# Kernel tuning notes

Hardware: AMD Instinct MI355X
Metric: run time of the kernel (lower is better)

## Reference

```python
"""Hybrid chunk-streaming encoder trunk: one inference step for two request groups that share weights.

Layers alternate two token mixers (layer i uses mixer i mod 2):
  even layers: short gated convolution mixer  y = W_out( B * causal_dwconv3( C * h ) ), [B|C|h] = x W_in
  odd layers : forgetting attention (FoX), 16 heads x 64, logits q.k/sqrt(d) + sum_{s<j<=t} log f_j,
               log f_j = log_sigmoid(x_j w_f + b_f) per head, per-frame causal, no other positional code.
Every layer: pre-RMSNorm token mixer + residual, pre-RMSNorm squared-ReLU MLP (4*D) + residual.
One final RMSNorm.

Inputs:
  x_prompt   (BATCH, SEQ, D_MODEL)          first SEQ frames of BATCH new streams (positions 0..SEQ-1)
  x_sample   (DEC_BATCH, DEC_SEQ, D_MODEL)  next frames of DEC_BATCH running streams (positions PAST_LEN..)
  state_conv (N_CONV, DEC_BATCH, CONV_WIDTH-1, D_MODEL)   last 2 conv-input rows (C*h) per conv layer
  cache_k    (N_FOX, DEC_BATCH, PAST_LEN, N_HEADS, HEAD_DIM)
  cache_v    (N_FOX, DEC_BATCH, PAST_LEN, N_HEADS, HEAD_DIM)
  cache_logf (N_FOX, DEC_BATCH, PAST_LEN, N_HEADS)          log forget value of each cached row
  weights (see setup_inputs).

Returns the tuple
  (y_prompt   (BATCH, SEQ, D_MODEL),
   y_sample   (DEC_BATCH, DEC_SEQ, D_MODEL),
   p_conv     (N_CONV, BATCH, CONV_WIDTH-1, D_MODEL)     conv state left by the prompt frames,
   p_k        (N_FOX, BATCH, SEQ, N_HEADS, HEAD_DIM)     K rows of the prompt frames,
   p_v        (N_FOX, BATCH, SEQ, N_HEADS, HEAD_DIM)     V rows of the prompt frames,
   p_logf     (N_FOX, BATCH, SEQ, N_HEADS)               log-forget rows of the prompt frames,
   s_conv     (N_CONV, DEC_BATCH, CONV_WIDTH-1, D_MODEL) updated conv state of the sample streams,
   s_k        (N_FOX, DEC_BATCH, DEC_SEQ, N_HEADS, HEAD_DIM) new K rows,
   s_v        (N_FOX, DEC_BATCH, DEC_SEQ, N_HEADS, HEAD_DIM) new V rows,
   s_logf     (N_FOX, DEC_BATCH, DEC_SEQ, N_HEADS)           new log-forget rows)
"""
import jax, jax.numpy as jnp
from jax import lax

D_MODEL = 1024
BATCH = 1
SEQ = 16384
DEPTH = 4
DEC_BATCH = 8
DEC_SEQ = 32
PAST_LEN = 2048

N_MIXERS = 2
N_CONV = (DEPTH + 1) // 2
N_FOX = DEPTH // 2
CONV_WIDTH = 3
N_HEADS = 16
HEAD_DIM = D_MODEL // N_HEADS
D_FF = 4 * D_MODEL
Q_BLOCK = 128
EPS = 1e-5
NEG = -1e30
FORGET_BIAS_CENTER = 2.0


def rmsnorm(x, g):
    xf = x.astype(jnp.float32)
    r = lax.rsqrt(jnp.mean(xf * xf, axis=-1, keepdims=True) + EPS)
    return (xf * r * g.astype(jnp.float32)).astype(x.dtype)


def conv_mixer(x, past, w_in, w_conv, w_out):
    T = x.shape[1]
    bch = x @ w_in
    b, c, h = jnp.split(bch, 3, axis=-1)
    u = c * h
    up = jnp.concatenate([past.astype(u.dtype), u], axis=1)
    conv = sum(w_conv[j] * up[:, j:j + T] for j in range(CONV_WIDTH))
    y = (b * conv) @ w_out
    return y, up[:, -(CONV_WIDTH - 1):]


def fox_project(x, w_in, b_f):
    N, T, _ = x.shape
    z = x @ w_in
    q = z[..., :D_MODEL].reshape(N, T, N_HEADS, HEAD_DIM) * (HEAD_DIM ** -0.5)
    k = z[..., D_MODEL:2 * D_MODEL].reshape(N, T, N_HEADS, HEAD_DIM)
    v = z[..., 2 * D_MODEL:3 * D_MODEL].reshape(N, T, N_HEADS, HEAD_DIM)
    logf = jax.nn.log_sigmoid((z[..., 3 * D_MODEL:] + b_f).astype(jnp.float32))
    return q, k, v, logf


def fox_prompt_attn(q, k, v, logf):
    B, S, H, Dh = q.shape
    nb = S // Q_BLOCK
    c = jnp.cumsum(logf.astype(jnp.float32), axis=1)
    c_k = c.transpose(0, 2, 1)
    kpos = jnp.arange(S)
    qb = q.reshape(B, nb, Q_BLOCK, H, Dh).transpose(1, 0, 2, 3, 4)
    cb = c.reshape(B, nb, Q_BLOCK, H).transpose(1, 0, 3, 2)

    def block(args):
        qi, ci, i = args
        qpos = i * Q_BLOCK + jnp.arange(Q_BLOCK)
        s = jnp.einsum('bqhd,bkhd->bhqk', qi, k, preferred_element_type=jnp.float32)
        s = s + ci[..., None] - c_k[:, :, None, :]
        s = jnp.where(kpos[None, :] <= qpos[:, None], s, NEG)
        p = jax.nn.softmax(s, axis=-1)
        return jnp.einsum('bhqk,bkhd->bqhd', p.astype(v.dtype), v)

    out = lax.map(block, (qb, cb, jnp.arange(nb)))
    return out.transpose(1, 0, 2, 3, 4).reshape(B, S, H * Dh)


def fox_sample_attn(q, k_all, v_all, logf_all, past_len):
    N, T, H, Dh = q.shape
    L = k_all.shape[1]
    c = jnp.cumsum(logf_all.astype(jnp.float32), axis=1).transpose(0, 2, 1)
    c_q = c[:, :, past_len:]
    s = jnp.einsum('bqhd,bkhd->bhqk', q, k_all, preferred_element_type=jnp.float32)
    s = s + c_q[..., None] - c[:, :, None, :]
    qpos = past_len + jnp.arange(T)
    kpos = jnp.arange(L)
    s = jnp.where(kpos[None, :] <= qpos[:, None], s, NEG)
    p = jax.nn.softmax(s, axis=-1)
    out = jnp.einsum('bhqk,bkhd->bqhd', p.astype(v_all.dtype), v_all)
    return out.reshape(N, T, H * Dh)


def trunk(x, conv_past, fox_past, norm_mix, norm_mlp, norm_final, conv_w_in, conv_w, conv_w_out,
          fox_w_in, fox_b_f, fox_w_out, mlp_w1, mlp_w2):
    conv_states, ks, vs, lfs = [], [], [], []
    for i in range(DEPTH):
        j = i // N_MIXERS
        h = rmsnorm(x, norm_mix[i])
        if i % N_MIXERS == 0:
            y, st = conv_mixer(h, conv_past[j], conv_w_in[j], conv_w[j], conv_w_out[j])
            conv_states.append(st)
        else:
            q, k, v, logf = fox_project(h, fox_w_in[j], fox_b_f[j])
            if fox_past is None:
                o = fox_prompt_attn(q, k, v, logf)
            else:
                ck, cv, cl = fox_past
                k_all = jnp.concatenate([ck[j].astype(k.dtype), k], axis=1)
                v_all = jnp.concatenate([cv[j].astype(v.dtype), v], axis=1)
                l_all = jnp.concatenate([cl[j].astype(jnp.float32), logf], axis=1)
                o = fox_sample_attn(q, k_all, v_all, l_all, ck.shape[2])
            y = o @ fox_w_out[j]
            ks.append(k)
            vs.append(v)
            lfs.append(logf)
        x = x + y
        h = rmsnorm(x, norm_mlp[i])
        x = x + jnp.square(jax.nn.relu(h @ mlp_w1[i])) @ mlp_w2[i]
    x = rmsnorm(x, norm_final)
    return x, jnp.stack(conv_states), jnp.stack(ks), jnp.stack(vs), jnp.stack(lfs)


def setup_inputs(seed: int = 0) -> dict:
    key = jax.random.key(seed)
    ks = jax.random.split(key, 20)
    f32 = jnp.float32
    nrm = lambda k, shape, scale: jax.random.normal(k, shape, f32) * scale
    d = D_MODEL
    return {
        "x_prompt": nrm(ks[0], (BATCH, SEQ, d), 1.0),
        "x_sample": nrm(ks[1], (DEC_BATCH, DEC_SEQ, d), 1.0),
        "state_conv": nrm(ks[2], (N_CONV, DEC_BATCH, CONV_WIDTH - 1, d), 1.0),
        "cache_k": nrm(ks[3], (N_FOX, DEC_BATCH, PAST_LEN, N_HEADS, HEAD_DIM), 1.0),
        "cache_v": nrm(ks[4], (N_FOX, DEC_BATCH, PAST_LEN, N_HEADS, HEAD_DIM), 1.0),
        "cache_logf": jax.nn.log_sigmoid(FORGET_BIAS_CENTER + nrm(ks[5], (N_FOX, DEC_BATCH, PAST_LEN, N_HEADS), 1.0)),
        "norm_mix": 1.0 + nrm(ks[6], (DEPTH, d), 0.02),
        "norm_mlp": 1.0 + nrm(ks[7], (DEPTH, d), 0.02),
        "norm_final": 1.0 + nrm(ks[8], (d,), 0.02),
        "conv_w_in": nrm(ks[9], (N_CONV, d, 3 * d), d ** -0.5),
        "conv_w": nrm(ks[10], (N_CONV, CONV_WIDTH, d), CONV_WIDTH ** -0.5),
        "conv_w_out": nrm(ks[11], (N_CONV, d, d), d ** -0.5),
        "fox_w_in": nrm(ks[12], (N_FOX, d, 3 * d + N_HEADS), d ** -0.5),
        "fox_b_f": FORGET_BIAS_CENTER + nrm(ks[13], (N_FOX, N_HEADS), 0.5),
        "fox_w_out": nrm(ks[14], (N_FOX, d, d), d ** -0.5),
        "mlp_w1": nrm(ks[15], (DEPTH, d, D_FF), d ** -0.5),
        "mlp_w2": nrm(ks[16], (DEPTH, D_FF, d), D_FF ** -0.5),
    }


def reference(x_prompt, x_sample, state_conv, cache_k, cache_v, cache_logf, norm_mix, norm_mlp,
              norm_final, conv_w_in, conv_w, conv_w_out, fox_w_in, fox_b_f, fox_w_out, mlp_w1, mlp_w2):
    weights = (norm_mix, norm_mlp, norm_final, conv_w_in, conv_w, conv_w_out,
               fox_w_in, fox_b_f, fox_w_out, mlp_w1, mlp_w2)
    zero_conv = jnp.zeros((N_CONV, x_prompt.shape[0], CONV_WIDTH - 1, D_MODEL), x_prompt.dtype)
    y_prompt, p_conv, p_k, p_v, p_logf = trunk(x_prompt, zero_conv, None, *weights)
    y_sample, s_conv, s_k, s_v, s_logf = trunk(x_sample, state_conv, (cache_k, cache_v, cache_logf), *weights)
    return (y_prompt, y_sample, p_conv, p_k, p_v, p_logf, s_conv, s_k, s_v, s_logf)
```

## Files before the change

kernel.hip:

```cpp
#include <hip/hip_runtime.h>
#include <hip/hip_cooperative_groups.h>
#include <cstdio>
#include <cstdint>
namespace cg = cooperative_groups;
#ifndef REPEAT_KIND
#define REPEAT_KIND -1
#endif
#ifndef MULTI_LAUNCH
#define MULTI_LAUNCH 0
#endif
constexpr int D = 1024, SEQ = 16384, NSB = 8, TS = 32, PAST = 2048, MS = NSB * TS, M = SEQ + MS, FF = 4096, NH = 16;
constexpr int HLD = 4096 + 64;
constexpr int LSP = 2112;
constexpr int KVROWS = SEQ + NSB * LSP;
constexpr float EPS = 1e-5f;
constexpr float LOG2E = 1.4426950408889634f;
constexpr float QC2 = 0.125f * 1.4426950408889634f;
namespace pg8 {
#define PG8_LAS __attribute__((address_space(3)))
typedef unsigned short bf16_t;
typedef short bf16x8 __attribute__((ext_vector_type(8)));
typedef float f32x4 __attribute__((ext_vector_type(4)));
typedef unsigned u32x4 __attribute__((ext_vector_type(4)));
constexpr int BM = 256, BK = 64, HALF = 128, HTB = HALF * BK * 2  , STAGE_BYTES = 8 * HTB, NXCD = 8, WGM = 8;

__host__ __device__ __forceinline__ int lds_byte(int r, int c) { const int st = (r >> 4) * 2 + (c >> 5), rr = r & 15, cc = c & 31, ob = rr * 64 + cc * 2; return st * 1024 + (ob ^ (((ob >> 9) & 1) << 5)); }
__host__ __device__ __forceinline__ void stage_rc(int b, int& R, int& C) { const int st = b / 1024, sb = b % 1024, swz = sb ^ (((sb >> 9) & 1) << 5); R = (st >> 1) * 16 + swz / 64; C = (st & 1) * 32 + (swz % 64) / 2; }
__host__ __device__ __forceinline__ int perm32(int rho) { const int n = rho >> 4, i = rho & 15; return 8 * (i >> 2) + 4 * n + (i & 3); }

struct Unit { int pm, pn; };
struct Gemm { const bf16_t* A; const bf16_t* Bt; int M, N, K, lda, ldb; };

struct StaticOrder {
    int nM, nN, nwg, G, c;
    __host__ __device__ void init(int M, int N, int G_, int c_) { nM = M / BM; nN = N / BM; nwg = nM * nN; G = G_; c = c_; }
    __host__ __device__ bool next(int i, Unit& u) const {
        const long L = (long)i * G + c; if (L >= nwg) return false;
        int wgid = (int)L; { const int q = nwg / NXCD, r = nwg % NXCD, xcd = wgid % NXCD, off = wgid / NXCD; wgid = (xcd < r ? xcd * (q + 1) : r * (q + 1) + (xcd - r) * q) + off; }
        const int nig = WGM * nN, gid = wgid / nig, fm = gid * WGM, gsz = (nM - fm) < WGM ? (nM - fm) : WGM;
        u.pm = fm + ((wgid % nig) % gsz); u.pn = (wgid % nig) / gsz; return true;
    }
    __device__ __forceinline__ void a_ready(const Unit&) const {}
    __device__ __forceinline__ void done(const Unit&) const {}
};
__device__ __forceinline__ unsigned cvt_pk_bf16(float lo, float hi) { unsigned r; asm volatile("v_cvt_pk_bf16_f32 %0, %1, %2" : "=v"(r) : "v"(lo), "v"(hi)); return r; }
typedef float f32x2 __attribute__((ext_vector_type(2)));
struct EpiG {
    static constexpr bool PERM = true, AFTER_DRAIN = false;
    int mode;
    bf16_t* O; int ldc;
    const float* rpart_in;
    float* Xf; bf16_t* Xb; float* rpart_out;
    bf16_t *Qb, *Kb, *Vb; float *outKp, *outVp, *outKs, *outVs; unsigned* qkm;
    const PG8_LAS float* rl; int pm0;
    const float* XinP;
    __device__ __forceinline__ void operator()(const f32x4 (&acc)[2][2][4][2], const Unit& u, int wr, int wc, int fr, int fq) const {
        const int rowb = u.pm * BM + wr * 64 + fr;
        const int colb = u.pn * BM + wc * 32 + 8 * fq;
        if (mode == 2) {
#pragma unroll
            for (int ai = 0; ai < 2; ++ai) {
#pragma unroll
                for (int mp = 0; mp < 2; ++mp) {
                f32x4 pre[2][2][2];
#pragma unroll
                for (int mm = 0; mm < 2; ++mm) { const float* xi = XinP + (size_t)(rowb + ai * HALF + (2 * mp + mm) * 16) * 1024 + colb;
#pragma unroll
                    for (int bj = 0; bj < 2; ++bj) { pre[mm][bj][0] = *(const f32x4*)(xi + bj * HALF); pre[mm][bj][1] = *(const f32x4*)(xi + bj * HALF + 4); } }
                asm volatile("" : "+v"(pre[0][0][0]), "+v"(pre[0][0][1]), "+v"(pre[0][1][0]), "+v"(pre[0][1][1]), "+v"(pre[1][0][0]), "+v"(pre[1][0][1]), "+v"(pre[1][1][0]), "+v"(pre[1][1][1]));
#pragma unroll
                for (int mm = 0; mm < 2; ++mm) { const int m = 2 * mp + mm;
                    const int row = rowb + ai * HALF + m * 16;
                    float* xp = Xf + (size_t)row * 1024 + colb; bf16_t* bp = Xb + (size_t)row * 1024 + colb; float ss = 0.f;
#pragma unroll
                    for (int bj = 0; bj < 2; ++bj) {
                        f32x4 x0 = pre[mm][bj][0], x1 = pre[mm][bj][1];
                        x0 += acc[ai][bj][m][0]; x1 += acc[ai][bj][m][1];
                        *(f32x4*)(xp + bj * HALF) = x0; *(f32x4*)(xp + bj * HALF + 4) = x1;
                        ss += (x0[0] * x0[0] + x0[1] * x0[1]) + (x0[2] * x0[2] + x0[3] * x0[3]) + (x1[0] * x1[0] + x1[1] * x1[1]) + (x1[2] * x1[2] + x1[3] * x1[3]);
                        u32x4 w; w.x = cvt_pk_bf16(x0[0], x0[1]); w.y = cvt_pk_bf16(x0[2], x0[3]); w.z = cvt_pk_bf16(x1[0], x1[1]); w.w = cvt_pk_bf16(x1[2], x1[3]);
                        *(u32x4*)(bp + bj * HALF) = w;
                    }
                    ss += __shfl_xor(ss, 16); ss += __shfl_xor(ss, 32);
                    if (fq == 0) rpart_out[(size_t)row * 16 + u.pn * 4 + wc] = ss;
                }
                }
            }
            return;
        }
        float rinv[2][4];
        if (u.pm == pm0) {
#pragma unroll
            for (int ai = 0; ai < 2; ++ai)
#pragma unroll
                for (int m = 0; m < 4; ++m) rinv[ai][m] = rl[wr * 64 + fr + ai * HALF + m * 16];
        } else
#pragma unroll
        for (int ai = 0; ai < 2; ++ai)
#pragma unroll
            for (int m = 0; m < 4; ++m) {
                const f32x4* rp = (const f32x4*)(rpart_in + (size_t)(rowb + ai * HALF + m * 16) * 16);
                const f32x4 a = rp[0], b = rp[1], c = rp[2], d = rp[3];
                const float s = ((a[0] + a[1]) + (a[2] + a[3])) + ((b[0] + b[1]) + (b[2] + b[3])) + ((c[0] + c[1]) + (c[2] + c[3])) + ((d[0] + d[1]) + (d[2] + d[3]));
                rinv[ai][m] = 1.0f / sqrtf(s * (1.0f / 1024.0f) + 1e-5f);
            }
        if (mode == 0 || mode == 3) {
#pragma unroll
            for (int ai = 0; ai < 2; ++ai)
#pragma unroll
                for (int m = 0; m < 4; ++m) {
                    bf16_t* rowp = O + (size_t)(rowb + ai * HALF + m * 16) * ldc + colb; const float r = rinv[ai][m];
#pragma unroll
                    for (int bj = 0; bj < 2; ++bj) {
                        f32x4 v0 = acc[ai][bj][m][0] * r, v1 = acc[ai][bj][m][1] * r;
                        if (mode == 3) {
#pragma unroll
                            for (int e = 0; e < 4; ++e) { const float a0 = fmaxf(v0[e], 0.f), a1 = fmaxf(v1[e], 0.f); v0[e] = a0 * a0; v1[e] = a1 * a1; }
                        }
                        u32x4 w; w.x = cvt_pk_bf16(v0[0], v0[1]); w.y = cvt_pk_bf16(v0[2], v0[3]); w.z = cvt_pk_bf16(v1[0], v1[1]); w.w = cvt_pk_bf16(v1[2], v1[3]);
                        *(u32x4*)(rowp + bj * HALF) = w;
                    }
                }
            return;
        }
        const int t = u.pn >> 2; const int colq = (u.pn & 3) * BM + wc * 32 + 8 * fq;
        const bool samp = (u.pm >= 64);
        float mx[2] = {0.f, 0.f};
#pragma unroll
        for (int ai = 0; ai < 2; ++ai)
#pragma unroll
            for (int m = 0; m < 4; ++m) {
                const int row = rowb + ai * HALF + m * 16; const float r = rinv[ai][m];
                const int sr = row - 16384;
                const size_t kvrow = samp ? (size_t)(16384 + (sr >> 5) * 2112 + 2048 + (sr & 31)) : (size_t)row;
#pragma unroll
                for (int bj = 0; bj < 2; ++bj) {
                    f32x4 v0 = acc[ai][bj][m][0] * r, v1 = acc[ai][bj][m][1] * r;
                    if (t < 2) {
                        float s = (v0[0] * v0[0] + v0[1] * v0[1]) + (v0[2] * v0[2] + v0[3] * v0[3]) + (v1[0] * v1[0] + v1[1] * v1[1]) + (v1[2] * v1[2] + v1[3] * v1[3]);
                        s += __shfl_xor(s, 16); s += __shfl_xor(s, 32); mx[bj] = fmaxf(mx[bj], s);
                    }
                    if (t == 0) {
                        v0 = v0 * 0.18033688011112042f; v1 = v1 * 0.18033688011112042f;
                        u32x4 w; w.x = cvt_pk_bf16(v0[0], v0[1]); w.y = cvt_pk_bf16(v0[2], v0[3]); w.z = cvt_pk_bf16(v1[0], v1[1]); w.w = cvt_pk_bf16(v1[2], v1[3]);
                        *(u32x4*)(Qb + (size_t)row * 1024 + colq + bj * HALF) = w;
                    } else {
                        u32x4 w; w.x = cvt_pk_bf16(v0[0], v0[1]); w.y = cvt_pk_bf16(v0[2], v0[3]); w.z = cvt_pk_bf16(v1[0], v1[1]); w.w = cvt_pk_bf16(v1[2], v1[3]);
                        bf16_t* kb = (t == 1 ? Kb : Vb) + kvrow * 1024 + colq + bj * HALF;
                        *(u32x4*)kb = w;
                        float* ob = samp ? ((t == 1 ? outKs : outVs) + (size_t)sr * 1024) : ((t == 1 ? outKp : outVp) + (size_t)row * 1024);
                        ob += colq + bj * HALF;
                        *(f32x4*)ob = v0; *(f32x4*)(ob + 4) = v1;
                    }
                }
            }
        if (t < 2) {
#pragma unroll
            for (int bj = 0; bj < 2; ++bj) {
                float v = mx[bj];
                v = fmaxf(v, __shfl_xor(v, 1)); v = fmaxf(v, __shfl_xor(v, 2)); v = fmaxf(v, __shfl_xor(v, 4)); v = fmaxf(v, __shfl_xor(v, 8));
                const int head = (u.pn & 3) * 4 + bj * 2 + (wc >> 1);
                if ((threadIdx.x & 63) == 0) atomicMax(qkm + t * 32 + head * 2 + (wc & 1), __float_as_uint(v));
            }
        }
    }
};
template <class Epi, class Sched, bool ALIGN_EPI = false, bool SP2 = false>
__device__ __forceinline__ void gemm_phase(PG8_LAS unsigned char* lds, const Gemm g, const Sched& S, const Epi& E) {
// ... 270 lines not shown
#pragma unroll
                for (int r = 0; r < 16; ++r) { const int kv = kq + (r & 3) + 8 * (r >> 2); if (kv > qpos) p0v[r] = -INFINITY; if (kv + 32 > qpos) p1v[r] = -INFINITY; }
            }
            float rm, rm2;
            { float a_ = __builtin_fmaxf(__builtin_fmaxf(p0v[0], p0v[1]), p1v[0]), b_ = __builtin_fmaxf(__builtin_fmaxf(p0v[2], p0v[3]), p1v[1]); a_ = __builtin_fmaxf(__builtin_fmaxf(a_, p1v[2]), p1v[3]);
#pragma unroll
              for (int r = 4; r < 16; r += 4) { a_ = __builtin_fmaxf(__builtin_fmaxf(a_, p0v[r]), p0v[r + 1]); b_ = __builtin_fmaxf(__builtin_fmaxf(b_, p0v[r + 2]), p0v[r + 3]); a_ = __builtin_fmaxf(__builtin_fmaxf(a_, p1v[r]), p1v[r + 1]); b_ = __builtin_fmaxf(__builtin_fmaxf(b_, p1v[r + 2]), p1v[r + 3]); }
              rm = __builtin_fmaxf(a_, b_); rm2 = rm; (void)rm2; }
            { auto rr = __builtin_amdgcn_permlane32_swap(__float_as_uint(rm), __float_as_uint(rm), false, false); rm = fmaxf(__uint_as_float(rr[0]), __uint_as_float(rr[1])); }
            if (t == tl_w) {
                mhat = rm;
                { float mm = mhat; mm = fminf(mm, __shfl_xor(mm, 1)); mm = fminf(mm, __shfl_xor(mm, 2)); mm = fminf(mm, __shfl_xor(mm, 4)); mm = fminf(mm, __shfl_xor(mm, 8)); mm = fminf(mm, __shfl_xor(mm, 16)); mmin = mm; }
#pragma unroll
                for (int r = 0; r < 16; ++r) { p0v[r] -= rm; p1v[r] -= rm; }
            } else if (__any(rm > 4.0f)) {
                const float dl = fmaxf(rm, 0.f); mhat += dl;
                { float mm = mhat; mm = fminf(mm, __shfl_xor(mm, 1)); mm = fminf(mm, __shfl_xor(mm, 2)); mm = fminf(mm, __shfl_xor(mm, 4)); mm = fminf(mm, __shfl_xor(mm, 8)); mm = fminf(mm, __shfl_xor(mm, 16)); mmin = mm; }
#pragma unroll
                for (int r = 0; r < 16; ++r) { p0v[r] -= dl; p1v[r] -= dl; }
                const float f = __builtin_amdgcn_exp2f(-dl); l_reg *= f;
                if (hi == 0) wsf[r32] = f;
                asm volatile("s_waitcnt lgkmcnt(0)" ::: "memory");
#pragma unroll
                for (int r = 0; r < 16; ++r) { const float fr_ = wsf[crow(r, hi)]; o[0][r] *= fr_; o[1][r] *= fr_; }
                asm volatile("s_waitcnt lgkmcnt(0)" ::: "memory");
            }
            float sacc = 0.f;
#pragma unroll
            for (int r = 0; r < 16; ++r) { p0v[r] = __builtin_amdgcn_exp2f(p0v[r]); p1v[r] = __builtin_amdgcn_exp2f(p1v[r]); sacc += p0v[r] + p1v[r]; }
            l_reg += sacc;
            VFrag vf; pv_reads<0>(vf, vb0 + sl * 8192); pv_reads<1>(vf, vb0 + sl * 8192);
            u32x4 pw0, pw1, pw2, pw3;
            pw0 = (u32x4){pk2(p0v[0], p0v[1]), pk2(p0v[2], p0v[3]), pk2(p0v[4], p0v[5]), pk2(p0v[6], p0v[7])};
            pw1 = (u32x4){pk2(p0v[8], p0v[9]), pk2(p0v[10], p0v[11]), pk2(p0v[12], p0v[13]), pk2(p0v[14], p0v[15])};
            pw2 = (u32x4){pk2(p1v[0], p1v[1]), pk2(p1v[2], p1v[3]), pk2(p1v[4], p1v[5]), pk2(p1v[6], p1v[7])};
            pw3 = (u32x4){pk2(p1v[8], p1v[9]), pk2(p1v[10], p1v[11]), pk2(p1v[12], p1v[13]), pk2(p1v[14], p1v[15])};
            pv_mfma(o, vf, __builtin_bit_cast(bf16x8, pw0), __builtin_bit_cast(bf16x8, pw1), __builtin_bit_cast(bf16x8, pw2), __builtin_bit_cast(bf16x8, pw3));
        }
    }
#undef ISSUE
    if (active) {
        { auto rr = __builtin_amdgcn_permlane32_swap(__float_as_uint(l_reg), __float_as_uint(l_reg), false, false); l_reg = __uint_as_float(rr[0]) + __uint_as_float(rr[1]); }
        if (hi == 0) wsf[32 + r32] = l_reg;
        asm volatile("s_waitcnt lgkmcnt(0)" ::: "memory");
        float rli[16];
#pragma unroll
        for (int r = 0; r < 16; ++r) rli[r] = __builtin_amdgcn_rcpf(wsf[32 + crow(r, hi)]);
        LAS bf16_t* stg = (LAS bf16_t*)(sh + A_OST + wave * 4096);
#pragma unroll
        for (int r = 0; r < 16; ++r) { const int orow = crow(r, hi);
#pragma unroll
            for (int d0 = 0; d0 < 2; ++d0) stg[orow * 64 + d0 * 32 + r32] = (bf16_t)(pk2(o[d0][r] * rli[r], 0.f) & 0xffffu); }
        asm volatile("s_waitcnt lgkmcnt(0)" ::: "memory");
        bf16_t* Ow = Ob + (qrow0 + wave * 32) * D + h * 64;
#pragma unroll
        for (int i = 0; i < 4; ++i) { const int row = i * 8 + (lane >> 3), ch = lane & 7; const u32x4 v = *(const LAS u32x4*)(stg + row * 64 + ch * 8); *(u32x4*)(Ow + (long)row * D + ch * 8) = v; }
    }
    asm volatile("s_waitcnt lgkmcnt(0)\n\ts_barrier" ::: "memory");
}

__device__ __forceinline__ void transpose_item(const float* W, int K, int N, int ldw, const float* g, bf16_t* WT, LAS float* scr, int item, int lane, int ldo = 0) {
    if (ldo == 0) ldo = K;
    const int nblk = N / 32, kb = item / nblk, nb = item % nblk, k0 = 64 * kb, n0 = 32 * nb;
    float tv[32];
#pragma unroll
    for (int i = 0; i < 32; ++i) tv[i] = W[(size_t)(k0 + 2 * i + (lane >> 5)) * ldw + n0 + (lane & 31)];
#pragma unroll
    for (int i = 0; i < 32; ++i) scr[(2 * i + (lane >> 5)) * 33 + (lane & 31)] = tv[i];
    asm volatile("s_waitcnt lgkmcnt(0)" ::: "memory");
    const int c = lane & 7;
    float gv[8];
#pragma unroll
    for (int e = 0; e < 8; ++e) gv[e] = g ? g[k0 + 8 * c + e] : 1.0f;
#pragma unroll
    for (int j = 0; j < 4; ++j) { const int n = (lane >> 3) + 8 * j; const LAS float* s = scr + (8 * c) * 33 + n;
        u32x4 o; o.x = pk2(s[0 * 33] * gv[0], s[1 * 33] * gv[1]); o.y = pk2(s[2 * 33] * gv[2], s[3 * 33] * gv[3]); o.z = pk2(s[4 * 33] * gv[4], s[5 * 33] * gv[5]); o.w = pk2(s[6 * 33] * gv[6], s[7 * 33] * gv[7]);
        *(u32x4*)(WT + (size_t)(n0 + n) * ldo + k0 + 8 * c) = o; }
    asm volatile("s_waitcnt lgkmcnt(0)" ::: "memory");
}


__device__ __forceinline__ void epi_small(const pg8::EpiG& E, int row, int col, f32x4 v, int lane, float r, const float* xinS) {
    if (E.mode == 2) {
        float* xp = E.Xf + (size_t)row * 1024 + col; f32x4 x = *(const f32x4*)(xinS + (size_t)(row - SEQ) * 1024 + col); x += v; *(f32x4*)xp = x;
        u32x2 w; w.x = pk2(x[0], x[1]); w.y = pk2(x[2], x[3]); *(u32x2*)(E.Xb + (size_t)row * 1024 + col) = w;
        float ss = (x[0] * x[0] + x[1] * x[1]) + (x[2] * x[2] + x[3] * x[3]);
        ss += __shfl_xor(ss, 1); ss += __shfl_xor(ss, 2); ss += __shfl_xor(ss, 4); ss += __shfl_xor(ss, 8);
        if ((lane & 15) == 0) E.rpart_out[(size_t)row * 16 + (col >> 6)] = ss;
        return;
    }
    v = v * r;
    if (E.mode == 0 || E.mode == 3) {
        if (E.mode == 3) {
#pragma unroll
            for (int e = 0; e < 4; ++e) { const float a0 = fmaxf(v[e], 0.f); v[e] = a0 * a0; } }
        u32x2 w; w.x = pk2(v[0], v[1]); w.y = pk2(v[2], v[3]); *(u32x2*)(E.O + (size_t)row * E.ldc + col) = w;
        return;
    }
    const int t = col >> 10, cq = col & 1023, sr = row - SEQ;
    if (t < 2) {
        float s = (v[0] * v[0] + v[1] * v[1]) + (v[2] * v[2] + v[3] * v[3]);
        s += __shfl_xor(s, 1); s += __shfl_xor(s, 2); s += __shfl_xor(s, 4); s += __shfl_xor(s, 8);
        if ((lane & 15) == 0) atomicMax(E.qkm + (t == 0 ? 80 : 64) + (cq >> 6), __float_as_uint(s));
    }
    if (t == 0) { v = v * QC2; u32x2 w; w.x = pk2(v[0], v[1]); w.y = pk2(v[2], v[3]); *(u32x2*)(E.Qb + (size_t)row * 1024 + cq) = w; }
    else {
        const size_t kvrow = (size_t)(SEQ + (sr >> 5) * LSP + PAST + (sr & 31));
        u32x2 w; w.x = pk2(v[0], v[1]); w.y = pk2(v[2], v[3]); *(u32x2*)((t == 1 ? E.Kb : E.Vb) + kvrow * 1024 + cq) = w;
        *(f32x4*)((t == 1 ? E.outKs : E.outVs) + (size_t)sr * 1024 + cq) = v;
    }
}
__device__ __forceinline__ void small_gemm(LAS unsigned char* lds, const bf16_t* A, int lda, const bf16_t* Bt, int ldb, int N, int K, const pg8::EpiG& E, int vcu, int G, int tid, int wave, const float* xinS) {
    const int lane = tid & 63, r32 = lane & 31, hi = lane >> 5, lrow = lane >> 3, lpc = lane & 7;
    LAS float* red = (LAS float*)lds;
    LAS unsigned char* stg = lds + wave * 13824;
    const int ntile = 8 * (N >> 6), kw = K >> 3;
    for (int tile = vcu; tile < ntile; tile += G) {
        const int rb = tile & 7, cb = tile >> 3;
        const bf16_t* ag = A + (size_t)(SEQ + rb * 32 + lrow) * lda + wave * kw + lpc * 8;
        const bf16_t* bg = Bt + (size_t)(cb * 64 + lrow) * ldb + wave * kw + lpc * 8;
        f32x16 c0 = f32x16{}, c1 = f32x16{};
        const float rrow = (E.mode == 2) ? 1.0f : rinv_row(E.rpart_in, SEQ + rb * 32 + (tid >> 4));
        for (int k0 = 0; k0 < kw; k0 += 128) {
            u32x4 ra[2][4], rv[2][8];
#pragma unroll
            for (int sb = 0; sb < 2; ++sb) {
#pragma unroll
                for (int i = 0; i < 4; ++i) ra[sb][i] = *(const u32x4*)(ag + (size_t)(8 * i) * lda + k0 + sb * 64);
#pragma unroll
                for (int i = 0; i < 8; ++i) rv[sb][i] = *(const u32x4*)(bg + (size_t)(8 * i) * ldb + k0 + sb * 64);
            }
            asm volatile("" : "+v"(ra[0][0]), "+v"(ra[0][1]), "+v"(ra[0][2]), "+v"(ra[0][3]), "+v"(ra[1][0]), "+v"(ra[1][1]), "+v"(ra[1][2]), "+v"(ra[1][3]),
                              "+v"(rv[0][0]), "+v"(rv[0][1]), "+v"(rv[0][2]), "+v"(rv[0][3]), "+v"(rv[0][4]), "+v"(rv[0][5]), "+v"(rv[0][6]), "+v"(rv[0][7]),
                              "+v"(rv[1][0]), "+v"(rv[1][1]), "+v"(rv[1][2]), "+v"(rv[1][3]), "+v"(rv[1][4]), "+v"(rv[1][5]), "+v"(rv[1][6]), "+v"(rv[1][7]));
#pragma unroll
            for (int sb = 0; sb < 2; ++sb) {
#pragma unroll
                for (int i = 0; i < 4; ++i) *(LAS u32x4*)(stg + (8 * i + lrow) * 144 + lpc * 16) = ra[sb][i];
#pragma unroll
                for (int i = 0; i < 8; ++i) *(LAS u32x4*)(stg + 4608 + (8 * i + lrow) * 144 + lpc * 16) = rv[sb][i];
                bf16x8 fa[4], fb0[4], fb1[4];
#pragma unroll
                for (int ks = 0; ks < 4; ++ks) { fa[ks] = *(const LAS bf16x8*)(stg + r32 * 144 + (2 * ks + hi) * 16);
                    fb0[ks] = *(const LAS bf16x8*)(stg + 4608 + r32 * 144 + (2 * ks + hi) * 16); fb1[ks] = *(const LAS bf16x8*)(stg + 4608 + (32 + r32) * 144 + (2 * ks + hi) * 16); }
#pragma unroll
                for (int ks = 0; ks < 4; ++ks) {
                    c0 = __builtin_amdgcn_mfma_f32_32x32x16_bf16(fb0[ks], fa[ks], c0, 0, 0, 0);
                    c1 = __builtin_amdgcn_mfma_f32_32x32x16_bf16(fb1[ks], fa[ks], c1, 0, 0, 0);
                }
            }
        }
        __syncthreads();
        LAS float* wr_ = red + wave * (32 * 68) + r32 * 68 + 4 * hi;
#pragma unroll
        for (int g = 0; g < 4; ++g) {
            *(LAS f32x4*)(wr_ + 8 * g) = (f32x4){c0[4 * g], c0[4 * g + 1], c0[4 * g + 2], c0[4 * g + 3]};
            *(LAS f32x4*)(wr_ + 32 + 8 * g) = (f32x4){c1[4 * g], c1[4 * g + 1], c1[4 * g + 2], c1[4 * g + 3]};
        }
        __syncthreads();
        const int m = tid >> 4, c4 = (tid & 15) * 4;
        f32x4 v = *(const LAS f32x4*)(red + m * 68 + c4);
#pragma unroll
        for (int w = 1; w < 8; ++w) v += *(const LAS f32x4*)(red + w * (32 * 68) + m * 68 + c4);
        epi_small(E, SEQ + rb * 32 + m, cb * 64 + c4, v, lane, rrow, xinS);
        __syncthreads();
    }
}
// ... 91 lines not shown
                    float* op = (row < SEQ) ? out + O_PLF + ((size_t)j * SEQ + row) * 16 : out + O_SLF + ((size_t)j * MS + (row - SEQ)) * 16; \
                    *(f32x4*)(op + 4 * fq) = lf; \
                } \
                { \
                    const float* ck = cache_k + (size_t)j * NSB * PAST * 1024; const float* cv = cache_v + (size_t)j * NSB * PAST * 1024; \
                    float kmax = 0.f; \
                    for (int hr0 = gw; hr0 < NSB * PAST * 2; hr0 += 4 * NGW) { \
                        f32x4 kk[4][2], vv[4][2]; \
_Pragma("unroll") \
                        for (int q = 0; q < 4; ++q) { const int hr = hr0 + q * NGW; const int b = hr >> 12, pos = (hr >> 1) & 2047, half = hr & 1; \
                            const size_t so = ((size_t)(b * PAST + pos)) * 1024 + half * 512 + lane * 8; \
                            kk[q][0] = *(const f32x4*)(ck + so); kk[q][1] = *(const f32x4*)(ck + so + 4); vv[q][0] = *(const f32x4*)(cv + so); vv[q][1] = *(const f32x4*)(cv + so + 4); } \
_Pragma("unroll") \
                        for (int q = 0; q < 4; ++q) { const int hr = hr0 + q * NGW; const int b = hr >> 12, pos = (hr >> 1) & 2047, half = hr & 1; \
                            const size_t dofs = ((size_t)(SEQ + b * LSP + pos)) * 1024 + half * 512 + lane * 8; \
                            const f32x4 k0 = kk[q][0], k1 = kk[q][1], v0 = vv[q][0], v1 = vv[q][1]; \
                            u32x4 w; w.x = pk2(k0[0], k0[1]); w.y = pk2(k0[2], k0[3]); w.z = pk2(k1[0], k1[1]); w.w = pk2(k1[2], k1[3]); \
                            *(u32x4*)(Kb + dofs) = w; \
                            w.x = pk2(v0[0], v0[1]); w.y = pk2(v0[2], v0[3]); w.z = pk2(v1[0], v1[1]); w.w = pk2(v1[2], v1[3]); \
                            *(u32x4*)(Vb + dofs) = w; \
                            float s = (k0[0] * k0[0] + k0[1] * k0[1]) + (k0[2] * k0[2] + k0[3] * k0[3]) + (k1[0] * k1[0] + k1[1] * k1[1]) + (k1[2] * k1[2] + k1[3] * k1[3]); \
                            s += __shfl_xor(s, 1); s += __shfl_xor(s, 2); s += __shfl_xor(s, 4); \
                            kmax = fmaxf(kmax, s); } \
                    } \
                    if ((lane & 7) == 0) atomicMax((unsigned*)(ws + WS_QKM) + j * 128 + 64 + (gw & 1) * 8 + (lane >> 3), __float_as_uint(kmax)); \
                    if (gw < NSB * 32) { \
                        const size_t dofs = ((size_t)(SEQ + (gw >> 5) * LSP + PAST + TS + (gw & 31))) * 1024 + lane * 16; \
                        const u32x4 z = {0u, 0u, 0u, 0u}; \
                        *(u32x4*)(Kb + dofs) = z; *(u32x4*)(Kb + dofs + 8) = z; *(u32x4*)(Vb + dofs) = z; *(u32x4*)(Vb + dofs + 8) = z; \
                    } \
                } \
} while (0)

template <bool COOP>
__global__ void __launch_bounds__(512, 2) fwd(Args a) {
    extern __shared__ __attribute__((aligned(16))) unsigned char smem[];
    LAS unsigned char* lds = (LAS unsigned char*)smem;
    const int tid0 = threadIdx.x, wave = __builtin_amdgcn_readfirstlane(tid0 >> 6);
    const int G = gridDim.x, bx = blockIdx.x;
    const int vcu = (G % 8 == 0) ? (bx % 8) * (G / 8) + bx / 8 : bx;
    const int gw = vcu * 8 + wave, NGW = G * 8;
    unsigned char* ws = a.ws;
    float* rpart = (float*)(ws + WS_RPART);
    float* LF = (float*)(ws + WS_LF);
    float* c2p = (float*)(ws + WS_C2P);
    float* c2s = (float*)(ws + WS_C2S);
    float* Xf = (float*)(ws + WS_XF);
    bf16_t* Xb = (bf16_t*)(ws + WS_XB);
    bf16_t* A2 = (bf16_t*)(ws + WS_A2);
    bf16_t* OV = (bf16_t*)(ws + WS_OV);
    bf16_t* Qb = (bf16_t*)(ws + WS_Q);
    bf16_t* Kb = (bf16_t*)(ws + WS_K);
    bf16_t* Vb = (bf16_t*)(ws + WS_V);
    const float* x_prompt = a.in[0]; const float* x_sample = a.in[1]; const float* state_conv = a.in[2];
    const float* cache_k = a.in[3]; const float* cache_v = a.in[4]; const float* cache_lf = a.in[5];
    const float* norm_mix = a.in[6]; const float* norm_mlp = a.in[7]; const float* norm_final = a.in[8];
    const float* conv_w_in = a.in[9]; const float* conv_w = a.in[10]; const float* conv_w_out = a.in[11];
    const float* fox_w_in = a.in[12]; const float* fox_b_f = a.in[13]; const float* fox_w_out = a.in[14];
    const float* mlp_w1 = a.in[15]; const float* mlp_w2 = a.in[16];
    float* out = a.out;
    volatile LAS unsigned* misc = (volatile LAS unsigned*)(lds + LDS_CTL);
    if (tid0 < 4) misc[tid0] = 0u;
    __syncthreads();
    XcdBarrier xbar; xbar.bar = (unsigned*)(ws + WS_BAR); xbar.x = 0; xbar.st = misc;

    for (int step = a.lo; step < a.hi; ++step) {
        if constexpr (COOP) {
            if (step == a.lo + 1) { cg::this_grid().sync(); xbar = xcd_barrier_post((unsigned*)(ws + WS_BAR), misc); }
            else if (step > a.lo + 1) xcd_barrier(xbar);
        }
        int kind;
        int j = 0, layer = 0;
        if (step == 0) kind = 0;
        else if (step == 23) kind = 10;
        else { const int s = step - 1; j = s / 11; const int r = s % 11;
            if (r < 5) { layer = 2 * j; kind = (r < 3) ? 1 + r : 4 + (r - 3); }
            else { layer = 2 * j + 1; const int q = r - 5; kind = (q < 4) ? 6 + q : 4 + (q - 4); } }

        for (int rep = 0; rep < ((kind == REPEAT_KIND) ? 2 : 1); ++rep) {
        int tid = tid0; asm volatile("" : "+v"(tid));
        const int lane = tid & 63;
        if (kind == 1 || kind == 3 || kind == 4 || kind == 5 || kind == 6 || kind == 9) {
            pg8::Gemm g; pg8::EpiG E{};
            E.rpart_in = rpart; E.rpart_out = rpart; E.Xf = Xf; E.Xb = Xb;
            if (kind == 1) { g = pg8::Gemm{Xb, (const bf16_t*)(ws + W_CIN + (size_t)j * 6 * MiB), M, 3072, 1024, 1024, 1024}; E.mode = 0; E.O = OV; E.ldc = 3072; }
            else if (kind == 3) { g = pg8::Gemm{A2, (const bf16_t*)(ws + W_COUT + (size_t)j * 2 * MiB), M, 1024, 1024, 1024, 1024}; E.mode = 2; }
            else if (kind == 4) { g = pg8::Gemm{Xb, (const bf16_t*)(ws + W_1 + (size_t)layer * 8 * MiB), M, 4096, 1024, 1024, 1024}; E.mode = 3; E.O = OV; E.ldc = HLD; }
            else if (kind == 5) { g = pg8::Gemm{OV, (const bf16_t*)(ws + W_2 + (size_t)layer * 9 * MiB), M, 1024, 4096, HLD, HLD}; E.mode = 2; }
            else if (kind == 6) { g = pg8::Gemm{Xb, (const bf16_t*)(ws + W_FIN + (size_t)j * 6 * MiB), M, 3072, 1024, 1024, 1024}; E.mode = 1;
                E.Qb = Qb; E.Kb = Kb; E.Vb = Vb; E.qkm = (unsigned*)(ws + WS_QKM) + j * 128;
                E.outKp = out + O_PK + (size_t)j * SEQ * 1024; E.outVp = out + O_PV + (size_t)j * SEQ * 1024;
                E.outKs = out + O_SK + (size_t)j * MS * 1024; E.outVs = out + O_SV + (size_t)j * MS * 1024; }
            else { g = pg8::Gemm{A2, (const bf16_t*)(ws + W_FO + (size_t)j * 2 * MiB), M, 1024, 1024, 1024, 1024}; E.mode = 2; }
            if (rep == 1 && E.mode == 2) { E.Xf = (float*)(ws + 410 * MiB); E.Xb = (bf16_t*)(ws + 479 * MiB); E.rpart_out = (float*)(ws + 514 * MiB); }
            const bool first_res = (kind == 3 && j == 0);
            E.XinP = first_res ? x_prompt : Xf; const float* xinS = first_res ? x_sample : Xf + (size_t)SEQ * 1024;
            E.rl = (const PG8_LAS float*)(lds + 131072); E.pm0 = -1;
            g.M = SEQ;
            pg8::StaticOrder S; S.init(g.M, g.N, G, bx);
            if (kind == 6 && (bx & 1)) F1_EXTRAS();
            if (E.mode != 2) {
                pg8::Unit u0; S.next(0, u0); E.pm0 = u0.pm;
                const int row = u0.pm * 256 + (tid >> 1); const f32x4* rp = (const f32x4*)(rpart + (size_t)row * 16 + (tid & 1) * 8);
                const f32x4 a_ = rp[0], b_ = rp[1]; float s_ = ((a_[0] + a_[1]) + (a_[2] + a_[3])) + ((b_[0] + b_[1]) + (b_[2] + b_[3]));
                s_ += __shfl_xor(s_, 1);
                if ((tid & 1) == 0) ((LAS float*)(lds + 131072))[tid >> 1] = 1.0f / sqrtf(s_ * (1.0f / 1024.0f) + EPS);
                __syncthreads();
            }
            pg8::gemm_phase<pg8::EpiG, pg8::StaticOrder, true, true>(lds, g, S, E);
            small_gemm(lds, g.A, g.lda, g.Bt, g.ldb, g.N, g.K, E, vcu, G, tid, wave, xinS);
            if (kind == 6 && !(bx & 1)) F1_EXTRAS();
        } else if (kind == 0) {
            LAS float* scr = (LAS float*)(lds + wave * 16384);
            for (int it = gw; it < 24576; it += NGW) {
                if (it < 8192) { const int jj = it >> 12, r = it & 4095;
                    if (r < 1536) transpose_item(conv_w_in + (size_t)jj * 1024 * 3072, 1024, 3072, 3072, norm_mix + (2 * jj) * 1024, (bf16_t*)(ws + W_CIN + (size_t)jj * 6 * MiB), scr, r, lane);
                    else if (r < 2048) transpose_item(conv_w_out + (size_t)jj * 1024 * 1024, 1024, 1024, 1024, nullptr, (bf16_t*)(ws + W_COUT + (size_t)jj * 2 * MiB), scr, r - 1536, lane);
                    else if (r < 3584) transpose_item(fox_w_in + (size_t)jj * 1024 * 3088, 1024, 3072, 3088, norm_mix + (2 * jj + 1) * 1024, (bf16_t*)(ws + W_FIN + (size_t)jj * 6 * MiB), scr, r - 2048, lane);
                    else transpose_item(fox_w_out + (size_t)jj * 1024 * 1024, 1024, 1024, 1024, nullptr, (bf16_t*)(ws + W_FO + (size_t)jj * 2 * MiB), scr, r - 3584, lane);
                } else { const int r0 = it - 8192, i = r0 >> 12, r = r0 & 4095;
                    if (r < 2048) transpose_item(mlp_w1 + (size_t)i * 1024 * 4096, 1024, 4096, 4096, norm_mlp + i * 1024, (bf16_t*)(ws + W_1 + (size_t)i * 8 * MiB), scr, r, lane);
                    else transpose_item(mlp_w2 + (size_t)i * 4096 * 1024, 4096, 1024, 1024, nullptr, (bf16_t*)(ws + W_2 + (size_t)i * 9 * MiB), scr, r - 2048, lane, HLD);
                }
            }
            for (int idx = gw * 64 + lane; idx < 2 * 16 * 1024; idx += NGW * 64) {
                const int jj = idx >> 14, hh = (idx >> 10) & 15, k = idx & 1023;
                const float v = fox_w_in[(size_t)jj * 1024 * 3088 + (size_t)k * 3088 + 3072 + hh] * norm_mix[(2 * jj + 1) * 1024 + k];
                ((bf16_t*)(ws + WS_WF))[idx] = (bf16_t)(pk2(v, 0.f) & 0xffffu);
            }
            for (int m = gw; m < M; m += NGW) {
                const float* xr = (m < SEQ) ? x_prompt + (size_t)m * 1024 : x_sample + (size_t)(m - SEQ) * 1024;
                f32x4 v[4]; float s = 0.f;
#pragma unroll
                for (int q = 0; q < 4; ++q) { v[q] = *(const f32x4*)(xr + q * 256 + lane * 4); s += (v[q][0] * v[q][0] + v[q][1] * v[q][1]) + (v[q][2] * v[q][2] + v[q][3] * v[q][3]); }
                s = wave_sum(s);
#pragma unroll
                for (int q = 0; q < 4; ++q) {
                    u32x2 w; w.x = pk2(v[q][0], v[q][1]); w.y = pk2(v[q][2], v[q][3]); *(u32x2*)(Xb + (size_t)m * 1024 + q * 256 + lane * 4) = w; }
                if (lane < 16) rpart[(size_t)m * 16 + lane] = (lane == 0) ? s : 0.f;
            }
            if (bx == 0) { ((unsigned*)(ws + WS_QKM))[tid] = 0u; for (int i = tid; i < XCD_BAR_WORDS; i += 512) ((unsigned*)(ws + WS_BAR))[i] = 0u; }
        } else if (kind == 2) {
            const bf16_t* BCH = OV; const float* cw = conv_w + (size_t)j * 3 * 1024;
            for (int it = gw; it < 2 * (SEQ / 16) + 2 * (MS / 4); it += NGW) {
                int ch, row0, R;
                if (it < 2 * (SEQ / 16)) { ch = it & 1; row0 = (it >> 1) * 16; R = 16; } else { const int s_ = it - 2 * (SEQ / 16); ch = s_ & 1; row0 = SEQ + (s_ >> 1) * 4; R = 4; }
                const int col = ch * 512 + lane * 8;
                float w0[8], w1[8], w2[8], um2[8], um1[8];
#pragma unroll
                for (int e = 0; e < 8; ++e) { w0[e] = cw[col + e]; w1[e] = cw[1024 + col + e]; w2[e] = cw[2048 + col + e]; }
                const bool samp = row0 >= SEQ; const int t0 = samp ? ((row0 - SEQ) & 31) : row0;
                if (t0 == 0) {
                    if (samp) { const int b = (row0 - SEQ) >> 5; const float* sp = state_conv + ((size_t)(j * NSB + b) * 2) * 1024 + col;
#pragma unroll
                        for (int e = 0; e < 8; ++e) { um2[e] = sp[e]; um1[e] = sp[1024 + e]; } }
                    else {
#pragma unroll
                        for (int e = 0; e < 8; ++e) { um2[e] = 0.f; um1[e] = 0.f; } }
                } else {
#pragma unroll
                    for (int q = 0; q < 2; ++q) { const bf16_t* rp = BCH + (size_t)(row0 - 2 + q) * 3072 + col;
                        const u32x4 c = *(const u32x4*)(rp + 1024), hh = *(const u32x4*)(rp + 2048);
#pragma unroll
                        for (int e = 0; e < 4; ++e) { const float ulo = bf_lo(c[e]) * bf_lo(hh[e]), uhi = bf_hi(c[e]) * bf_hi(hh[e]);
                            if (q == 0) { um2[2 * e] = ulo; um2[2 * e + 1] = uhi; } else { um1[2 * e] = ulo; um1[2 * e + 1] = uhi; } } }
                }
                for (int r4 = 0; r4 < R; r4 += 4) {
                u32x4 bbq[4], cq[4], hq[4];
#pragma unroll
                for (int q = 0; q < 4; ++q) { const bf16_t* rp = BCH + (size_t)(row0 + r4 + q) * 3072 + col; bbq[q] = *(const u32x4*)rp; cq[q] = *(const u32x4*)(rp + 1024); hq[q] = *(const u32x4*)(rp + 2048); }
                asm volatile("" : "+v"(bbq[0]), "+v"(bbq[1]), "+v"(bbq[2]), "+v"(bbq[3]), "+v"(cq[0]), "+v"(cq[1]), "+v"(cq[2]), "+v"(cq[3]), "+v"(hq[0]), "+v"(hq[1]), "+v"(hq[2]), "+v"(hq[3]));
#pragma unroll
                for (int q = 0; q < 4; ++q) {
                    const int r = r4 + q; const int row = row0 + r;
                    const u32x4 bb = bbq[q], c = cq[q], hh = hq[q];
                    float uu[8], vv[8];
#pragma unroll
                    for (int e = 0; e < 4; ++e) { uu[2 * e] = bf_lo(c[e]) * bf_lo(hh[e]); uu[2 * e + 1] = bf_hi(c[e]) * bf_hi(hh[e]); }
#pragma unroll
                    for (int e = 0; e < 4; ++e) {
                        vv[2 * e] = bf_lo(bb[e]) * (w0[2 * e] * um2[2 * e] + w1[2 * e] * um1[2 * e] + w2[2 * e] * uu[2 * e]);
                        vv[2 * e + 1] = bf_hi(bb[e]) * (w0[2 * e + 1] * um2[2 * e + 1] + w1[2 * e + 1] * um1[2 * e + 1] + w2[2 * e + 1] * uu[2 * e + 1]); }
                    u32x4 w; w.x = pk2(vv[0], vv[1]); w.y = pk2(vv[2], vv[3]); w.z = pk2(vv[4], vv[5]); w.w = pk2(vv[6], vv[7]);
                    *(u32x4*)(A2 + (size_t)row * 1024 + col) = w;
                    float* so = nullptr;
                    if (!samp) { if (row >= SEQ - 2) so = out + O_PCONV + ((size_t)j * 2 + (row - (SEQ - 2))) * 1024 + col; }
                    else { const int sr = row - SEQ, tt = sr & 31; if (tt >= 30) so = out + O_SCONV + ((size_t)(j * NSB + (sr >> 5)) * 2 + (tt - 30)) * 1024 + col; }
                    if (so) { *(f32x4*)so = (f32x4){uu[0], uu[1], uu[2], uu[3]}; *(f32x4*)(so + 4) = (f32x4){uu[4], uu[5], uu[6], uu[7]}; }
#pragma unroll
                    for (int e = 0; e < 8; ++e) { um2[e] = um1[e]; um1[e] = uu[e]; }
                }
                }
            }
        } else if (kind == 7) {
            if (bx < 144) {
                LAS float* red = (LAS float*)(lds + 80 * 1024);
                LAS float* sv = (LAS float*)lds;
                const bool pr = bx < 16; const int hh = pr ? bx : ((bx - 16) & 15), b = pr ? 0 : ((bx - 16) >> 4);
                const int n = pr ? SEQ : (PAST + TS), per = pr ? 32 : 5;
                const float* clf = cache_lf + ((size_t)(j * NSB + b) * PAST) * 16 + hh;
                const float* nlf = pr ? LF + hh : LF + (size_t)(SEQ + b * 32) * 16 + hh;
                float* dst = pr ? c2p + (size_t)hh * SEQ : c2s + (size_t)(b * 16 + hh) * LSP;
                if (pr) {
                    float v[32];
#pragma unroll
                    for (int i = 0; i < 32; ++i) v[i] = nlf[(size_t)(i * 512 + tid) * 16];
#pragma unroll
                    for (int i = 0; i < 32; ++i) { const int pos = i * 512 + tid; sv[pos + (pos >> 5)] = v[i]; }
                } else {
                    float v[5];
#pragma unroll
                    for (int i = 0; i < 5; ++i) { const int pos = i * 512 + tid; v[i] = (pos < PAST) ? clf[(size_t)pos * 16] : (pos < n ? nlf[(size_t)(pos - PAST) * 16] : 0.f); }
#pragma unroll
                    for (int i = 0; i < 5; ++i) { const int pos = i * 512 + tid; sv[pos + (pos >> 5)] = v[i]; }
                }
                __syncthreads();
                const int s0 = tid * per; float tot = 0.f;
                for (int i = 0; i < per; ++i) { const int pos = s0 + i; if (pos < n) tot += sv[pos + (pos >> 5)]; }
                float inc = tot;
#pragma unroll
                for (int o = 1; o < 64; o <<= 1) { const float t = __shfl_up(inc, o); if (lane >= o) inc += t; }
                if (lane == 63) red[wave] = inc;
                __syncthreads();
                float run = inc - tot;
                for (int w = 0; w < wave; ++w) run += red[w];
                for (int i = 0; i < per; ++i) { const int pos = s0 + i; if (pos < n) { run += sv[pos + (pos >> 5)]; sv[pos + (pos >> 5)] = run * LOG2E; } }
                __syncthreads();
                for (int pos = tid; pos < n; pos += 512) dst[pos] = sv[pos + (pos >> 5)];
                __syncthreads();
            }
        } else if (kind == 8) {
            const unsigned* qkm = (const unsigned*)(ws + WS_QKM) + j * 128;
            unsigned* qctr = (unsigned*)(ws + WS_QKM) + 256 + j * 64;
            volatile LAS int* aord = (volatile LAS int*)(lds + A_END); volatile LAS float* atot = (volatile LAS float*)(lds + A_END + 64); volatile LAS unsigned* aq = (volatile LAS unsigned*)(lds + A_END + 128);
            volatile LAS float* acs = (volatile LAS float*)(lds + A_END + 192);
            if (tid < 16) { atot[tid] = c2p[(size_t)tid * SEQ + SEQ - 1];
                const float qn2_ = fmaxf(__uint_as_float(qkm[tid * 2]) + __uint_as_float(qkm[tid * 2 + 1]), __uint_as_float(qkm[80 + tid]));
                const float kn2_ = fmaxf(__uint_as_float(qkm[32 + tid * 2]) + __uint_as_float(qkm[32 + tid * 2 + 1]), __uint_as_float(qkm[64 + tid]));
                acs[tid] = QC2 * 1.02f * sqrtf(qn2_ * kn2_); }
            __syncthreads();
            if (tid < 16) { const float me = atot[tid]; int rk = 0; for (int o2 = 0; o2 < 16; ++o2) { const float ot = atot[o2]; rk += (ot > me || (ot == me && o2 < tid)) ? 1 : 0; } aord[rk] = tid; }
            __syncthreads();
            if (tid == 0) aq[0] = atomicAdd(qctr, 1u);
            __syncthreads();
            int q = (int)aq[0];
            while (q < 1024 + 128) {
                unsigned nq = 0u; if (tid == 0) nq = atomicAdd(qctr, 1u);
                int hh, nrows, p0; long qrow0, kvbase; const float* c2seq;
                if (q >= 128) { const int qq = q - 128; hh = aord[qq >> 6]; const int qb = 63 - (qq & 63); qrow0 = 256 * qb; kvbase = 0; p0 = 256 * qb; nrows = 256; c2seq = c2p + (size_t)hh * SEQ; }
                else { const int sI = q, b = sI >> 4;   hh = sI & 15; qrow0 = SEQ + 32 * b; kvbase = SEQ + (long)b * LSP; p0 = PAST; nrows = 32; c2seq = c2s + (size_t)(b * 16 + hh) * LSP; }
// ... 57 lines not shown
```

Baseline: 2.681 ms.

## Read residual from bf16 stream and skip fp32 residual writes except final layer

The residual-add epilogues now read the previous residual from the bf16 copy instead of the fp32 buffer. The fp32 residual is only written in the last MLP down-projection, which cuts per-row traffic from 4-byte reads and writes to 2-byte reads. The conv loop also handles sample rows in 16-row groups, which is valid because the 32-frame streams align to 16. The risk is precision: the residual stream is now rounded to bf16 at every layer instead of accumulating in fp32.

```diff
diff --git a/kernel.hip b/kernel.hip
--- a/kernel.hip
+++ b/kernel.hip
@@ -60,30 +60,29 @@
         if (mode == 2) {
 #pragma unroll
             for (int ai = 0; ai < 2; ++ai) {
-#pragma unroll
-                for (int mp = 0; mp < 2; ++mp) {
-                f32x4 pre[2][2][2];
-#pragma unroll
-                for (int mm = 0; mm < 2; ++mm) { const float* xi = XinP + (size_t)(rowb + ai * HALF + (2 * mp + mm) * 16) * 1024 + colb;
-#pragma unroll
-                    for (int bj = 0; bj < 2; ++bj) { pre[mm][bj][0] = *(const f32x4*)(xi + bj * HALF); pre[mm][bj][1] = *(const f32x4*)(xi + bj * HALF + 4); } }
-                asm volatile("" : "+v"(pre[0][0][0]), "+v"(pre[0][0][1]), "+v"(pre[0][1][0]), "+v"(pre[0][1][1]), "+v"(pre[1][0][0]), "+v"(pre[1][0][1]), "+v"(pre[1][1][0]), "+v"(pre[1][1][1]));
-#pragma unroll
-                for (int mm = 0; mm < 2; ++mm) { const int m = 2 * mp + mm;
+                u32x4 pre[4][2];
+#pragma unroll
+                for (int m = 0; m < 4; ++m) { const bf16_t* xi = Xb + (size_t)(rowb + ai * HALF + m * 16) * 1024 + colb;
+#pragma unroll
+                    for (int bj = 0; bj < 2; ++bj) pre[m][bj] = *(const u32x4*)(xi + bj * HALF); }
+                asm volatile("" : "+v"(pre[0][0]), "+v"(pre[0][1]), "+v"(pre[1][0]), "+v"(pre[1][1]), "+v"(pre[2][0]), "+v"(pre[2][1]), "+v"(pre[3][0]), "+v"(pre[3][1]));
+#pragma unroll
+                for (int m = 0; m < 4; ++m) {
                     const int row = rowb + ai * HALF + m * 16;
-                    float* xp = Xf + (size_t)row * 1024 + colb; bf16_t* bp = Xb + (size_t)row * 1024 + colb; float ss = 0.f;
+                    bf16_t* bp = Xb + (size_t)row * 1024 + colb; float ss = 0.f;
 #pragma unroll
                     for (int bj = 0; bj < 2; ++bj) {
-                        f32x4 x0 = pre[mm][bj][0], x1 = pre[mm][bj][1];
+                        const u32x4 pw = pre[m][bj];
+                        f32x4 x0 = {__uint_as_float(pw.x << 16), __uint_as_float(pw.x & 0xffff0000u), __uint_as_float(pw.y << 16), __uint_as_float(pw.y & 0xffff0000u)};
+                        f32x4 x1 = {__uint_as_float(pw.z << 16), __uint_as_float(pw.z & 0xffff0000u), __uint_as_float(pw.w << 16), __uint_as_float(pw.w & 0xffff0000u)};
                         x0 += acc[ai][bj][m][0]; x1 += acc[ai][bj][m][1];
-                        *(f32x4*)(xp + bj * HALF) = x0; *(f32x4*)(xp + bj * HALF + 4) = x1;
+                        if (Xf) { float* xp = Xf + (size_t)row * 1024 + colb; *(f32x4*)(xp + bj * HALF) = x0; *(f32x4*)(xp + bj * HALF + 4) = x1; }
                         ss += (x0[0] * x0[0] + x0[1] * x0[1]) + (x0[2] * x0[2] + x0[3] * x0[3]) + (x1[0] * x1[0] + x1[1] * x1[1]) + (x1[2] * x1[2] + x1[3] * x1[3]);
                         u32x4 w; w.x = cvt_pk_bf16(x0[0], x0[1]); w.y = cvt_pk_bf16(x0[2], x0[3]); w.z = cvt_pk_bf16(x1[0], x1[1]); w.w = cvt_pk_bf16(x1[2], x1[3]);
                         *(u32x4*)(bp + bj * HALF) = w;
                     }
                     ss += __shfl_xor(ss, 16); ss += __shfl_xor(ss, 32);
                     if (fq == 0) rpart_out[(size_t)row * 16 + u.pn * 4 + wc] = ss;
-                }
                 }
             }
             return;
@@ -520,7 +519,9 @@
 
 __device__ __forceinline__ void epi_small(const pg8::EpiG& E, int row, int col, f32x4 v, int lane, float r, const float* xinS) {
     if (E.mode == 2) {
-        float* xp = E.Xf + (size_t)row * 1024 + col; f32x4 x = *(const f32x4*)(xinS + (size_t)(row - SEQ) * 1024 + col); x += v; *(f32x4*)xp = x;
+        const u32x2 pw = *(const u32x2*)(E.Xb + (size_t)row * 1024 + col);
+        f32x4 x = {__uint_as_float(pw.x << 16), __uint_as_float(pw.x & 0xffff0000u), __uint_as_float(pw.y << 16), __uint_as_float(pw.y & 0xffff0000u)};
+        x += v; if (E.Xf) *(f32x4*)(E.Xf + (size_t)row * 1024 + col) = x;
         u32x2 w; w.x = pk2(x[0], x[1]); w.y = pk2(x[2], x[3]); *(u32x2*)(E.Xb + (size_t)row * 1024 + col) = w;
         float ss = (x[0] * x[0] + x[1] * x[1]) + (x[2] * x[2] + x[3] * x[3]);
         ss += __shfl_xor(ss, 1); ss += __shfl_xor(ss, 2); ss += __shfl_xor(ss, 4); ss += __shfl_xor(ss, 8);
@@ -778,11 +779,11 @@
         const int lane = tid & 63;
         if (kind == 1 || kind == 3 || kind == 4 || kind == 5 || kind == 6 || kind == 9) {
             pg8::Gemm g; pg8::EpiG E{};
-            E.rpart_in = rpart; E.rpart_out = rpart; E.Xf = Xf; E.Xb = Xb;
+            E.rpart_in = rpart; E.rpart_out = rpart; E.Xf = nullptr; E.Xb = Xb;
             if (kind == 1) { g = pg8::Gemm{Xb, (const bf16_t*)(ws + W_CIN + (size_t)j * 6 * MiB), M, 3072, 1024, 1024, 1024}; E.mode = 0; E.O = OV; E.ldc = 3072; }
             else if (kind == 3) { g = pg8::Gemm{A2, (const bf16_t*)(ws + W_COUT + (size_t)j * 2 * MiB), M, 1024, 1024, 1024, 1024}; E.mode = 2; }
             else if (kind == 4) { g = pg8::Gemm{Xb, (const bf16_t*)(ws + W_1 + (size_t)layer * 8 * MiB), M, 4096, 1024, 1024, 1024}; E.mode = 3; E.O = OV; E.ldc = HLD; }
-            else if (kind == 5) { g = pg8::Gemm{OV, (const bf16_t*)(ws + W_2 + (size_t)layer * 9 * MiB), M, 1024, 4096, HLD, HLD}; E.mode = 2; }
+            else if (kind == 5) { g = pg8::Gemm{OV, (const bf16_t*)(ws + W_2 + (size_t)layer * 9 * MiB), M, 1024, 4096, HLD, HLD}; E.mode = 2; if (layer == 3) E.Xf = Xf;   }
             else if (kind == 6) { g = pg8::Gemm{Xb, (const bf16_t*)(ws + W_FIN + (size_t)j * 6 * MiB), M, 3072, 1024, 1024, 1024}; E.mode = 1;
                 E.Qb = Qb; E.Kb = Kb; E.Vb = Vb; E.qkm = (unsigned*)(ws + WS_QKM) + j * 128;
                 E.outKp = out + O_PK + (size_t)j * SEQ * 1024; E.outVp = out + O_PV + (size_t)j * SEQ * 1024;
@@ -838,10 +839,8 @@
             if (bx == 0) { ((unsigned*)(ws + WS_QKM))[tid] = 0u; for (int i = tid; i < XCD_BAR_WORDS; i += 512) ((unsigned*)(ws + WS_BAR))[i] = 0u; }
         } else if (kind == 2) {
             const bf16_t* BCH = OV; const float* cw = conv_w + (size_t)j * 3 * 1024;
-            for (int it = gw; it < 2 * (SEQ / 16) + 2 * (MS / 4); it += NGW) {
-                int ch, row0, R;
-                if (it < 2 * (SEQ / 16)) { ch = it & 1; row0 = (it >> 1) * 16; R = 16; } else { const int s_ = it - 2 * (SEQ / 16); ch = s_ & 1; row0 = SEQ + (s_ >> 1) * 4; R = 4; }
-                const int col = ch * 512 + lane * 8;
+            for (int it = gw; it < 2 * (M / 16); it += NGW) {
+                const int ch = it & 1, row0 = (it >> 1) * 16, col = ch * 512 + lane * 8;
                 float w0[8], w1[8], w2[8], um2[8], um1[8];
 #pragma unroll
                 for (int e = 0; e < 8; ++e) { w0[e] = cw[col + e]; w1[e] = cw[1024 + col + e]; w2[e] = cw[2048 + col + e]; }
@@ -861,7 +860,7 @@
                         for (int e = 0; e < 4; ++e) { const float ulo = bf_lo(c[e]) * bf_lo(hh[e]), uhi = bf_hi(c[e]) * bf_hi(hh[e]);
                             if (q == 0) { um2[2 * e] = ulo; um2[2 * e + 1] = uhi; } else { um1[2 * e] = ulo; um1[2 * e + 1] = uhi; } } }
                 }
-                for (int r4 = 0; r4 < R; r4 += 4) {
+                for (int r4 = 0; r4 < 16; r4 += 4) {
                 u32x4 bbq[4], cq[4], hq[4];
 #pragma unroll
                 for (int q = 0; q < 4; ++q) { const bf16_t* rp = BCH + (size_t)(row0 + r4 + q) * 3072 + col; bbq[q] = *(const u32x4*)rp; cq[q] = *(const u32x4*)(rp + 1024); hq[q] = *(const u32x4*)(rp + 2048); }
```

After: 2.543 ms. 1.05x faster.
